# Kernel optimization log

Measured on AMD Instinct MI355X. Metric: run time of the kernel, lower is better.

## Reference

```python
import jax, jax.numpy as jnp
from jax import lax

D_MODEL = 1024
BATCH = 2
SEQ = 16384
DEPTH = 1

R_HEADS = 8
R_HEAD_DIM = 64
R_WIDTH = R_HEADS * R_HEAD_DIM
DECAY_LORA = 64
ICLR_LORA = 64
GATE_LORA = 160
LNX_EPS = 64e-5
R_COLS = 3 * R_WIDTH + DECAY_LORA + ICLR_LORA + GATE_LORA
N_Q_HEADS = 8
N_KV_HEADS = 2
GQA = N_Q_HEADS // N_KV_HEADS
HEAD_DIM = 64
N_WIDTH = N_Q_HEADS * HEAD_DIM
KV_WIDTH = N_KV_HEADS * HEAD_DIM
N_COLS = N_WIDTH + 6 * KV_WIDTH + 3 * N_Q_HEADS
CMP_BLOCK = 32
CMP_STRIDE = 16
CMP_HIDDEN = 256
SEL_BLOCK = 64
SEL_TOPK = 16
WINDOW = 512
Q_BLOCK = 128
ROPE_THETA = 500000.0
ROT_DIM = HEAD_DIM // 4
IN_COLS = R_COLS + N_COLS
MIX_WIDTH = R_WIDTH + N_WIDTH
D_FF = ((8 * D_MODEL + 3 * 256 - 1) // (3 * 256)) * 256
NORM_EPS = 1e-6
MASK = -1e30
FORCE = 1e6


def rms_norm(x, g):
    xf = x.astype(jnp.float32)
    y = xf * lax.rsqrt(jnp.mean(xf * xf, axis=-1, keepdims=True) + NORM_EPS)
    return (y * g.astype(jnp.float32)).astype(x.dtype)


def partial_rope(x, pos):
    half = ROT_DIM // 2
    inv_freq = jnp.power(jnp.float32(ROPE_THETA), -jnp.arange(half, dtype=jnp.float32) * 2.0 / ROT_DIM)
    ang = pos.astype(jnp.float32)[..., None] * inv_freq
    cos = jnp.cos(ang)[:, :, None, :]
    sin = jnp.sin(ang)[:, :, None, :]
    xf = x.astype(jnp.float32)
    x1 = xf[..., :half]
    x2 = xf[..., half:ROT_DIM]
    out = jnp.concatenate([x1 * cos - x2 * sin, x2 * cos + x1 * sin, xf[..., ROT_DIM:]], axis=-1)
    return out.astype(x.dtype)


def rwkv7_group(cols, mu_shift, w0, w2, a0, a2, g2, k_k, k_a, r_k, lnx_w, lnx_b):
    B, S, _ = cols.shape
    f32 = jnp.float32
    prev = jnp.pad(cols, ((0, 0), (1, 0), (0, 0)))[:, :-1]
    cols = cols + (prev - cols) * mu_shift
    o = 0
    r = cols[..., o:o + R_WIDTH]; o += R_WIDTH
    k = cols[..., o:o + R_WIDTH]; o += R_WIDTH
    v = cols[..., o:o + R_WIDTH]; o += R_WIDTH
    w_lat = cols[..., o:o + DECAY_LORA]; o += DECAY_LORA
    a_lat = cols[..., o:o + ICLR_LORA]; o += ICLR_LORA
    g_lat = cols[..., o:o + GATE_LORA]

    w = -jax.nn.softplus(-(w0 + jnp.tanh(w_lat) @ w2).astype(f32)) - 0.5
    decay = jnp.exp(-jnp.exp(w))
    a = jax.nn.sigmoid((a0 + a_lat @ a2).astype(f32))
    g = jax.nn.sigmoid(g_lat) @ g2
    kk = (k * k_k).astype(f32)
    k_mod = k.astype(f32) * (1.0 + (a - 1.0) * k_a.astype(f32))

    heads = lambda t: t.astype(f32).reshape(B, S, R_HEADS, R_HEAD_DIM)
    kk = heads(kk)
    kk = kk / jnp.maximum(jnp.sqrt(jnp.sum(kk * kk, axis=-1, keepdims=True)), 1e-12)
    rh, kh, vh, ah, wh = heads(r), heads(k_mod), heads(v), heads(a), heads(decay)

    def step(state, inp):
        r_t, w_t, k_t, v_t, an_t, b_t = inp
        sa = jnp.einsum('bhvk,bhk->bhv', state, an_t)
        state = state * w_t[:, :, None, :] + sa[..., None] * b_t[:, :, None, :] + v_t[..., None] * k_t[:, :, None, :]
        return state, jnp.einsum('bhvk,bhk->bhv', state, r_t)

    seq_first = lambda t: jnp.moveaxis(t, 1, 0)
    state0 = jnp.zeros((B, R_HEADS, R_HEAD_DIM, R_HEAD_DIM), f32)
    xs = (seq_first(rh), seq_first(wh), seq_first(kh), seq_first(vh), seq_first(-kk), seq_first(kk * ah))
    _, y = lax.scan(step, state0, xs)
    y = jnp.moveaxis(y, 0, 1)

    mean = jnp.mean(y, axis=-1, keepdims=True)
    var = jnp.mean(jnp.square(y - mean), axis=-1, keepdims=True)
    y = ((y - mean) * lax.rsqrt(var + LNX_EPS)).reshape(B, S, R_WIDTH) * lnx_w + lnx_b
    bonus = jnp.sum(rh * kh * r_k.astype(f32), axis=-1, keepdims=True) * vh
    y = (y + bonus.reshape(B, S, R_WIDTH)) * g
    return y.astype(cols.dtype)


def compress(t, pe, w1, b1, w2):
    B, Hk, S, D = t.shape
    n_blk = S // CMP_STRIDE
    n_sub = CMP_BLOCK // CMP_STRIDE
    n_cmp = n_blk - n_sub + 1
    blocks = t.reshape(B, Hk, n_blk, CMP_STRIDE, D)
    win = jnp.concatenate([blocks[:, :, i:i + n_cmp] for i in range(n_sub)], axis=3)
    win = (win + pe).reshape(B, Hk, n_cmp, CMP_BLOCK * D)
    return jax.nn.silu(win @ w1 + b1) @ w2


def nsa_group(cols, positions, pe_k, wk1, bk1, wk2, pe_v, wv1, bv1, wv2):
    B, S, _ = cols.shape
    f32 = jnp.float32
    scale = HEAD_DIM ** -0.5
    q = partial_rope(cols[..., :N_WIDTH].reshape(B, S, N_Q_HEADS, HEAD_DIM), positions)
    q = q.reshape(B, S, N_KV_HEADS, GQA, HEAD_DIM).transpose(0, 2, 3, 1, 4)

    def kv(i, rope):
        o = N_WIDTH + i * KV_WIDTH
        t = cols[..., o:o + KV_WIDTH].reshape(B, S, N_KV_HEADS, HEAD_DIM)
        if rope:
            t = partial_rope(t, positions)
        return t.transpose(0, 2, 1, 3)

    k_cmp, v_cmp = kv(0, False), kv(1, False)
    k_slc, v_slc = kv(2, True), kv(3, True)
    k_win, v_win = kv(4, True), kv(5, True)
    gates = jax.nn.sigmoid(cols[..., N_WIDTH + 6 * KV_WIDTH:].reshape(B, S, N_KV_HEADS, GQA, 3))
    gates = gates.transpose(0, 2, 3, 1, 4)

    kc = compress(k_cmp, pe_k, wk1, bk1, wk2)
    vc = compress(v_cmp, pe_v, wv1, bv1, wv2)
    n_cmp = kc.shape[2]
    pos_c = positions[:, CMP_BLOCK - 1::CMP_STRIDE][:, :n_cmp]
    kc = partial_rope(kc.transpose(0, 2, 1, 3), pos_c).transpose(0, 2, 1, 3)
    cmp_end = jnp.arange(n_cmp) * CMP_STRIDE + CMP_BLOCK - 1

    n_sel = S // SEL_BLOCK
    n_top = min(SEL_TOPK, n_sel)
    ks_blocks = k_slc.reshape(B, N_KV_HEADS, n_sel, SEL_BLOCK, HEAD_DIM)
    vs_blocks = v_slc.reshape(B, N_KV_HEADS, n_sel, SEL_BLOCK, HEAD_DIM)
    c_start = jnp.arange(n_cmp)[:, None] * CMP_STRIDE
    s_start = jnp.arange(n_sel)[None, :] * SEL_BLOCK
    cover = ((c_start < s_start + SEL_BLOCK) & (c_start + CMP_BLOCK > s_start)).astype(f32)
    sel_ids = jnp.arange(n_sel)
    bidx = jnp.arange(B)[:, None, None, None]
    hidx = jnp.arange(N_KV_HEADS)[None, :, None, None]

    kw_pad = jnp.pad(k_win, ((0, 0), (0, 0), (WINDOW, 0), (0, 0)))
    vw_pad = jnp.pad(v_win, ((0, 0), (0, 0), (WINDOW, 0), (0, 0)))

    def q_block(qb):
        start = qb * Q_BLOCK
        t = start + jnp.arange(Q_BLOCK)
        qq = lax.dynamic_slice_in_dim(q, start, Q_BLOCK, axis=3)
        gg = lax.dynamic_slice_in_dim(gates, start, Q_BLOCK, axis=3)

        s = jnp.einsum('bkgqd,bknd->bkgqn', qq, kc).astype(f32) * scale
        valid = cmp_end[None, :] <= t[:, None]
        p = jax.nn.softmax(jnp.where(valid, s, MASK), axis=-1)
        p = jnp.where(valid, p, 0.0)
        o_cmp = jnp.einsum('bkgqn,bknd->bkgqd', p.astype(vc.dtype), vc)

        imp = jnp.sum(p, axis=2) @ cover
        cur = t // SEL_BLOCK
        forced = (sel_ids[None] == 0) | (sel_ids[None] == cur[:, None]) | (sel_ids[None] == cur[:, None] - 1)
        score = jnp.where(forced, FORCE, jnp.where(sel_ids[None] <= cur[:, None], imp, MASK))
        _, idx = lax.top_k(score, n_top)
        k_sel = ks_blocks[bidx, hidx, idx]
        v_sel = vs_blocks[bidx, hidx, idx]
        tok = idx[..., None] * SEL_BLOCK + jnp.arange(SEL_BLOCK)
        valid = (tok <= t[:, None, None])[:, :, None]
        s = jnp.einsum('bkgqd,bkqjld->bkgqjl', qq, k_sel).astype(f32) * scale
        s = jnp.where(valid, s, MASK).reshape(B, N_KV_HEADS, GQA, Q_BLOCK, n_top * SEL_BLOCK)
        p = jax.nn.softmax(s, axis=-1).reshape(B, N_KV_HEADS, GQA, Q_BLOCK, n_top, SEL_BLOCK)
        o_sel = jnp.einsum('bkgqjl,bkqjld->bkgqd', p.astype(v_sel.dtype), v_sel)

        kw = lax.dynamic_slice_in_dim(kw_pad, start, WINDOW + Q_BLOCK, axis=2)
        vw = lax.dynamic_slice_in_dim(vw_pad, start, WINDOW + Q_BLOCK, axis=2)
        kpos = start - WINDOW + jnp.arange(WINDOW + Q_BLOCK)
        valid = (kpos[None] <= t[:, None]) & (kpos[None] > t[:, None] - WINDOW) & (kpos[None] >= 0)
        s = jnp.einsum('bkgqd,bksd->bkgqs', qq, kw).astype(f32) * scale
        p = jax.nn.softmax(jnp.where(valid, s, MASK), axis=-1)
        o_win = jnp.einsum('bkgqs,bksd->bkgqd', p.astype(vw.dtype), vw)

        o = gg[..., 0:1] * o_cmp + gg[..., 1:2] * o_sel + gg[..., 2:3] * o_win
        return o.astype(cols.dtype)

    out = lax.map(q_block, jnp.arange(S // Q_BLOCK))
    out = jnp.moveaxis(out, 0, 3).reshape(B, N_KV_HEADS, GQA, S, HEAD_DIM)
    return out.transpose(0, 3, 1, 2, 4).reshape(B, S, N_WIDTH)


def swiglu(x, w_gate, w_up, w_down):
    return (jax.nn.silu(x @ w_gate) * (x @ w_up)) @ w_down


def setup_inputs(seed: int = 0) -> dict:
    key = jax.random.key(seed)
    ks = iter(jax.random.split(key, 40))
    f32 = jnp.float32
    L = DEPTH
    nrm = lambda shape, s: jax.random.normal(next(ks), shape, f32) * s
    uni = lambda shape, lo, hi: jax.random.uniform(next(ks), shape, f32, lo, hi)
    x = nrm((BATCH, SEQ, D_MODEL), 1.0)
    positions = (jax.random.randint(next(ks), (BATCH, 1), 0, 4096, jnp.int32)
                 + jnp.arange(SEQ, dtype=jnp.int32)[None, :])
    return {
        "x": x,
        "positions": positions,
        "norm_mix": 1.0 + nrm((L, D_MODEL), 0.02),
        "w_in": nrm((L, D_MODEL, IN_COLS), D_MODEL ** -0.5),
        "mu_shift": uni((L, R_COLS), 0.0, 1.0),
        "w0": uni((L, R_WIDTH), -6.0, -1.0),
        "w2": nrm((L, DECAY_LORA, R_WIDTH), 0.1),
        "a0": nrm((L, R_WIDTH), 0.1),
        "a2": nrm((L, ICLR_LORA, R_WIDTH), 0.1),
        "g2": nrm((L, GATE_LORA, R_WIDTH), GATE_LORA ** -0.5),
        "k_k": 0.85 + nrm((L, R_WIDTH), 0.05),
        "k_a": 1.0 + nrm((L, R_WIDTH), 0.05),
        "r_k": nrm((L, R_HEADS, R_HEAD_DIM), 0.1),
        "lnx_w": 1.0 + nrm((L, R_WIDTH), 0.02),
        "lnx_b": nrm((L, R_WIDTH), 0.01),
        "pe_k": nrm((L, CMP_BLOCK, HEAD_DIM), 0.1),
        "wk1": nrm((L, CMP_BLOCK * HEAD_DIM, CMP_HIDDEN), (CMP_BLOCK * HEAD_DIM) ** -0.5),
        "bk1": nrm((L, CMP_HIDDEN), 0.01),
        "wk2": nrm((L, CMP_HIDDEN, HEAD_DIM), CMP_HIDDEN ** -0.5),
        "pe_v": nrm((L, CMP_BLOCK, HEAD_DIM), 0.1),
        "wv1": nrm((L, CMP_BLOCK * HEAD_DIM, CMP_HIDDEN), (CMP_BLOCK * HEAD_DIM) ** -0.5),
        "bv1": nrm((L, CMP_HIDDEN), 0.01),
        "wv2": nrm((L, CMP_HIDDEN, HEAD_DIM), CMP_HIDDEN ** -0.5),
        "w_out": nrm((L, MIX_WIDTH, D_MODEL), MIX_WIDTH ** -0.5),
        "norm_ffn": 1.0 + nrm((L, D_MODEL), 0.02),
        "w_gate": nrm((L, D_MODEL, D_FF), D_MODEL ** -0.5),
        "w_up": nrm((L, D_MODEL, D_FF), D_MODEL ** -0.5),
        "w_down": nrm((L, D_FF, D_MODEL), D_FF ** -0.5),
        "norm_final": 1.0 + nrm((D_MODEL,), 0.02),
    }

# ... rest of the reference not shown
```

## Files before the change

kernel.hip:

```cpp
#include <hip/hip_runtime.h>
#include <hip/hip_cooperative_groups.h>
#include <cstdio>
namespace cg = cooperative_groups;

#ifndef MK_SINGLE
#define MK_SINGLE 1
#endif

#define DI __device__ __forceinline__
typedef unsigned short bf16_t;
typedef short bf16x8 __attribute__((ext_vector_type(8)));
typedef float f32x16 __attribute__((ext_vector_type(16)));
typedef __bf16 bf2_t __attribute__((ext_vector_type(2)));
typedef float f2_t __attribute__((ext_vector_type(2)));

constexpr int T_ = 32768, S_ = 16384;
constexpr int PLD = 3200;
constexpr int QC = 1856, KVC = 2368, GC = 3136;
constexpr int DFF = 2816;
constexpr int NTHR = 256;
constexpr float QSC = 0.125f * 1.4426950408889634f;

#define MFMA32(a, b, c) __builtin_amdgcn_mfma_f32_32x32x16_bf16((a), (b), (c), 0, 0, 0)

// ... 462 lines not shown
                *(uint4*)kt = ra_; *(uint4*)(kt + 8) = rb_;
#pragma unroll
                for (int q = 2; q < 8; ++q) *(uint4*)(kt + q * 8) = *(const uint4*)(ptr + q * 8);
            }
        }
        {
            const bf16_t* ptr = p.proj + (size_t)gi * PLD + KVC + (sel ? 5 : 3) * 128 + hk * 64;
            bf16_t* vt = vtile + (size_t)((sel * 2 + hk) * 64) * 72 + tok;
            unpack8(*(const uint4*)ptr, a); unpack8(*(const uint4*)(ptr + 8), b);
#pragma unroll
            for (int e = 0; e < 8; ++e) { const float x1 = a[e], x2 = b[e]; a[e] = x1 * cc[e] - x2 * sn[e]; b[e] = x2 * cc[e] + x1 * sn[e]; }
#pragma unroll
            for (int e = 0; e < 8; ++e) { vt[e * 72] = f2bf(a[e]); vt[(8 + e) * 72] = f2bf(b[e]); }
#pragma unroll
            for (int q = 2; q < 8; ++q) {
                const uint4 u = *(const uint4*)(ptr + q * 8);
                const unsigned w[4] = {u.x, u.y, u.z, u.w};
#pragma unroll
                for (int e = 0; e < 4; ++e) { vt[(q * 8 + 2 * e) * 72] = (bf16_t)(w[e] & 0xffffu); vt[(q * 8 + 2 * e + 1) * 72] = (bf16_t)(w[e] >> 16); }
            }
        }
    }
    __syncthreads();
    const int b = tt0 >> 14, s0 = tt0 & (S_ - 1);
#pragma unroll
    for (int i = 0; i < 8; ++i) {
        const int c = tid + i * 256, grp = c >> 9, d = (c >> 3) & 63, ch = c & 7, sel = grp >> 1, hk = grp & 1;
        const uint4 u = *(const uint4*)&vtile[(size_t)(grp * 64 + d) * 72 + ch * 8];
        *(uint4*)(p.vT + ((size_t)((sel * 4 + b * 2 + hk) * 64 + d)) * S_ + s0 + ch * 8) = u;
    }
    const int blk = s0 >> 6;
#pragma unroll
    for (int i = 0; i < 4; ++i) {
        const int c = tid + i * 256, hk = c >> 9, g8 = (c >> 6) & 7, ln = c & 63, rr = ln & 31, hh = ln >> 5;
        const size_t dsto = ((size_t)(((b * 2 + hk) * 256 + blk) * 8 + g8) * 64 + ln) * 8;
        {
            const int mt = g8 >> 2, ks = g8 & 3;
            *(uint4*)(p.ksw + dsto) = *(const uint4*)&ktile[(size_t)(hk * 64 + mt * 32 + rr) * 72 + ks * 16 + hh * 8];
        }
        {
            const int mt = g8 >> 2, s2 = (g8 >> 1) & 1, dt = g8 & 1;
            const bf16_t* row = &vtile[(size_t)((0 * 2 + hk) * 64 + dt * 32 + rr) * 72 + mt * 32 + 16 * s2 + 4 * hh];
            const uint2 lo = *(const uint2*)row, hi = *(const uint2*)(row + 8);
            *(uint4*)(p.vsw + dsto) = make_uint4(lo.x, lo.y, hi.x, hi.y);
        }
    }
}

DI void cmp1_item(const P& p, const int it, char* smem) {
    const int kv = it >> 6, bhk = (it >> 4) & 3, mt = (it >> 1) & 7, nt = it & 1, b = bhk >> 1, hk = bhk & 1;
    AFCmp af{p.proj + (size_t)(b * S_) * PLD + KVC + kv * 128 + hk * 64};
    EpiHid ep{p.hid + (size_t)((kv * 4 + bhk) * 1024) * 256, p.b1p + kv * 256};
    gemm_tile<1>(af, p.w1T + (size_t)(kv * 256 + nt * 128) * 2048, 2048, mt * 128, nt * 128, ep, smem);
}
DI void cmp2_item(const P& p, const int it, char* smem) {
    const int kv = it >> 5, bhk = (it >> 3) & 3, mt = it & 7, b = bhk >> 1;
    AFPlain af{p.hid + (size_t)((kv * 4 + bhk) * 1024) * 256, 256};
    if (kv == 0) { EpiKc ep{p.kc + (size_t)bhk * 1024 * 64, p.cosT, p.sinT, b * S_}; gemm_tile<1>(af, p.wc2T, 256, mt * 128, 0, ep, smem); }
    else { EpiVc ep{p.vcT + (size_t)bhk * 64 * 1024, smem}; gemm_tile<1>(af, p.wc2T + 128 * 256, 256, mt * 128, 0, ep, smem); }
}
DI void phase2(const P& p, char* smem) {
    for (int it = blockIdx.x; it < 128 + 512 + 1024; it += gridDim.x) {
        if (it < 128) cmp1_item(p, it, smem);
        else if (it < 640) rope_item(p, it - 128, smem);
        else rwkv_prep(p, it - 640, smem);
    }
}
DI void phase3(const P& p, char* smem) {
    for (int it = blockIdx.x; it < 64; it += gridDim.x) cmp2_item(p, it, smem);
}

template <int CTRL> DI float dpp_add(float x) { return x + __int_as_float(__builtin_amdgcn_mov_dpp(__float_as_int(x), CTRL, 0xF, 0xF, true)); }
DI float red16(float x) { x = dpp_add<0xB1>(x); x = dpp_add<0x4E>(x); x = dpp_add<0x141>(x); x = dpp_add<0x140>(x); return x; }

DI void cvt_store(const uint4 u, const bool isom, float* d) {
    float f0 = bflo(u.x), f1 = bfhi(u.x), f2 = bflo(u.y), f3 = bfhi(u.y), f4 = bflo(u.z), f5 = bfhi(u.z), f6 = bflo(u.w), f7 = bfhi(u.w);
// ... 55 lines not shown
        uint4 ra0, ra1, ra2, ra3, ra4, ra5, rb0, rb1, rb2, rb3, rb4, rb5;
#define SLOAD(R, CH) { const bf16_t* sp_ = sbase + (size_t)(CH) * 6144 + (size_t)ht * 8; \
        R##0 = *(const uint4*)(sp_); R##1 = *(const uint4*)(sp_ + 1024); R##2 = *(const uint4*)(sp_ + 2048); R##3 = *(const uint4*)(sp_ + 3072); R##4 = *(const uint4*)(sp_ + 4096); R##5 = *(const uint4*)(sp_ + 5120); }
#define SSTORE(R, BI) { float* d_ = buf + (BI) * 6144 + ht * 8; const bool om_ = (ht % 48) < 8; \
        cvt_store(R##0, om_, d_); cvt_store(R##1, ((ht + 128) % 48) < 8, d_ + 1024); cvt_store(R##2, ((ht + 256) % 48) < 8, d_ + 2048); \
        cvt_store(R##3, ((ht + 384) % 48) < 8, d_ + 3072); cvt_store(R##4, ((ht + 512) % 48) < 8, d_ + 4096); cvt_store(R##5, ((ht + 640) % 48) < 8, d_ + 5120); }
#define YRED(C) { const float* ys_ = ysrc + ((C) & 1) * 2048; const float4 a_ = *(const float4*)ys_, b_ = *(const float4*)(ys_ + 4), c_ = *(const float4*)(ys_ + 8), d_ = *(const float4*)(ys_ + 12); \
        yout[(size_t)((C) * 16 + ystep) * 512] = ((a_.x + a_.y) + (a_.z + a_.w)) + ((b_.x + b_.y) + (b_.z + b_.w)) + ((c_.x + c_.y) + (c_.z + c_.w)) + ((d_.x + d_.y) + (d_.z + d_.w)); }
        SLOAD(ra, 1)
        for (int c = 0; c < 1024; c += 2) {
            if (c + 2 < 1024) SLOAD(rb, c + 2)
            SSTORE(ra, 1)
            if (c >= 1) YRED(c - 1)
            __syncthreads();
            if (c + 3 < 1024) SLOAD(ra, c + 3)
            if (c + 2 < 1024) SSTORE(rb, 0)
            YRED(c)
            __syncthreads();
        }
        YRED(1023)
#undef SLOAD
#undef SSTORE
#undef YRED
    }
}

struct AttnSmem {
    bf16_t k[64 * 72];
    bf16_t vt[64 * 68];
    float imp[32 * 256];
    unsigned selbits[32 * 8];
    unsigned wunion[4 * 8];
    unsigned bunion[8];
    int unit;
    int pad_[3];
    uint4 q[4 * 4 * 64];
};

#define ATTN_LOAD(KBASE, KSTRIDE, VTBASE, VTSTRIDE, NEEDV) { \
    rk0 = *(const uint4*)((KBASE) + (size_t)(tid >> 3) * (KSTRIDE) + (tid & 7) * 8); \
    rk1 = *(const uint4*)((KBASE) + (size_t)((tid >> 3) + 32) * (KSTRIDE) + (tid & 7) * 8); \
    if (NEEDV) { rv0 = *(const uint4*)((VTBASE) + (size_t)(tid >> 3) * (VTSTRIDE) + (tid & 7) * 8); \
                 rv1 = *(const uint4*)((VTBASE) + (size_t)((tid >> 3) + 32) * (VTSTRIDE) + (tid & 7) * 8); } }
#define ATTN_STORE(NEEDV) { \
    *(uint4*)&sm.k[(tid >> 3) * 72 + (tid & 7) * 8] = rk0; *(uint4*)&sm.k[((tid >> 3) + 32) * 72 + (tid & 7) * 8] = rk1; \
    if (NEEDV) { bf16_t* d0_ = &sm.vt[(tid >> 3) * 68 + (tid & 7) * 8]; bf16_t* d1_ = &sm.vt[((tid >> 3) + 32) * 68 + (tid & 7) * 8]; \
        *(uint2*)d0_ = make_uint2(rv0.x, rv0.y); *(uint2*)(d0_ + 4) = make_uint2(rv0.z, rv0.w); \
        *(uint2*)d1_ = make_uint2(rv1.x, rv1.y); *(uint2*)(d1_ + 4) = make_uint2(rv1.z, rv1.w); } }

template <int MODE, bool EM>
DI void attn_tile(AttnSmem& sm, const uint4* qs, f32x16 (&o)[2], float& m, float& l, const float inv_l, const int lo, const int hi, const bool lane_on,
                  const int lane, const int tokl, const int jbase) {
    const int rr = lane & 31, hh = lane >> 5;
    f32x16 s[2];
#pragma unroll
    for (int mt = 0; mt < 2; ++mt) {
#pragma unroll
        for (int i = 0; i < 16; ++i) s[mt][i] = 0.f;
#pragma unroll
        for (int ks = 0; ks < 4; ++ks) {
            const bf16x8 kf = *(const bf16x8*)&sm.k[(mt * 32 + rr) * 72 + ks * 16 + hh * 8];
            const bf16x8 qv = __builtin_bit_cast(bf16x8, qs[ks * 64]);
            s[mt] = MFMA32(kf, qv, s[mt]);
        }
        asm volatile("" ::: "memory");
    }
// ... 86 lines not shown
#define PIPE_STORES(S) { *(u32x4*)&sm.k[lr * 72 + lc] = S##k0; *(u32x4*)&sm.k[(lr + 32) * 72 + lc] = S##k1; \
        if (NEEDV) { bf16_t* d0_ = &sm.vt[lr * 68 + lc]; bf16_t* d1_ = &sm.vt[(lr + 32) * 68 + lc]; \
            *(uint2*)d0_ = make_uint2(S##v0.x, S##v0.y); *(uint2*)(d0_ + 4) = make_uint2(S##v0.z, S##v0.w); \
            *(uint2*)d1_ = make_uint2(S##v1.x, S##v1.y); *(uint2*)(d1_ + 4) = make_uint2(S##v1.z, S##v1.w); } }
    int jn = next(j);
    PIPE_LOADS(A, j)
    PIPE_LOADS(B, (jn >= 0 ? jn : j))
    while (true) {
        __syncthreads();
        PIPE_WAIT(A)
        PIPE_STORES(A)
        __syncthreads();
        const int jnn = jn >= 0 ? next(jn) : -1;
        PIPE_LOADS(A, (jnn >= 0 ? jnn : j))
        comp(j);
        if (jn < 0) break;
        __syncthreads();
        PIPE_WAIT(B)
        PIPE_STORES(B)
        __syncthreads();
        const int jnnn = jnn >= 0 ? next(jnn) : -1;
        PIPE_LOADS(B, (jnnn >= 0 ? jnnn : jn))
        comp(jn);
        if (jnn < 0) break;
        j = jnn; jn = jnnn;
    }
    asm volatile("s_waitcnt vmcnt(0)" : "+v"(Ak0), "+v"(Ak1), "+v"(Av0), "+v"(Av1), "+v"(Bk0), "+v"(Bk1), "+v"(Bv0), "+v"(Bv1));
#undef PIPE_LOADS
#undef PIPE_WAIT
#undef PIPE_STORES
}


template <bool EM>
DI void sel_scores(const u32x4 k0, const u32x4 k1, const u32x4 k2, const u32x4 k3, const u32x4 k4, const u32x4 k5, const u32x4 k6, const u32x4 k7,
                   const uint4* qs, float& l, const int lo, const int hi, const bool lane_on, const int lane,
                   u32x4& pf0, u32x4& pf1, u32x4& pf2, u32x4& pf3) {
    const int hh = lane >> 5;
    f32x16 s0, s1;
#pragma unroll
    for (int i = 0; i < 16; ++i) { s0[i] = 0.f; s1[i] = 0.f; }
    {
        const bf16x8 q0 = __builtin_bit_cast(bf16x8, qs[0]), q1 = __builtin_bit_cast(bf16x8, qs[64]), q2 = __builtin_bit_cast(bf16x8, qs[128]), q3 = __builtin_bit_cast(bf16x8, qs[192]);
        s0 = MFMA32(__builtin_bit_cast(bf16x8, k0), q0, s0); s1 = MFMA32(__builtin_bit_cast(bf16x8, k4), q0, s1);
        s0 = MFMA32(__builtin_bit_cast(bf16x8, k1), q1, s0); s1 = MFMA32(__builtin_bit_cast(bf16x8, k5), q1, s1);
        s0 = MFMA32(__builtin_bit_cast(bf16x8, k2), q2, s0); s1 = MFMA32(__builtin_bit_cast(bf16x8, k6), q2, s1);
        s0 = MFMA32(__builtin_bit_cast(bf16x8, k3), q3, s0); s1 = MFMA32(__builtin_bit_cast(bf16x8, k7), q3, s1);
    }
    float psum = 0.f;
    if (EM) {
        const int lo2 = lo - 4 * hh, hi2 = hi - 4 * hh;
#pragma unroll
        for (int i = 0; i < 16; ++i) {
            const int kc_ = (i & 3) + 8 * (i >> 2);
            float v = (kc_ >= lo2 && kc_ <= hi2) ? s0[i] : -1e30f;
            float w = (kc_ + 32 >= lo2 && kc_ + 32 <= hi2) ? s1[i] : -1e30f;
            v = __builtin_amdgcn_exp2f(v); w = __builtin_amdgcn_exp2f(w);
            s0[i] = v; s1[i] = w; psum += v + w;
        }
    } else {
        const float off = lane_on ? 0.f : -1e30f;
#pragma unroll
        for (int i = 0; i < 16; ++i) {
            const float v = __builtin_amdgcn_exp2f(s0[i] + off), w = __builtin_amdgcn_exp2f(s1[i] + off);
            s0[i] = v; s1[i] = w; psum += v + w;
        }
    }
    l += psum;
    pf0.x = pack2(s0[0], s0[1]); pf0.y = pack2(s0[2], s0[3]); pf0.z = pack2(s0[4], s0[5]); pf0.w = pack2(s0[6], s0[7]);
    pf1.x = pack2(s0[8], s0[9]); pf1.y = pack2(s0[10], s0[11]); pf1.z = pack2(s0[12], s0[13]); pf1.w = pack2(s0[14], s0[15]);
    pf2.x = pack2(s1[0], s1[1]); pf2.y = pack2(s1[2], s1[3]); pf2.z = pack2(s1[4], s1[5]); pf2.w = pack2(s1[6], s1[7]);
    pf3.x = pack2(s1[8], s1[9]); pf3.y = pack2(s1[10], s1[11]); pf3.z = pack2(s1[12], s1[13]); pf3.w = pack2(s1[14], s1[15]);
}
DI void sel_pv(const u32x4 v0, const u32x4 v1, const u32x4 v2, const u32x4 v3, const u32x4 v4, const u32x4 v5, const u32x4 v6, const u32x4 v7,
               const u32x4 pf0, const u32x4 pf1, const u32x4 pf2, const u32x4 pf3, f32x16 (&o)[2]) {
    o[0] = MFMA32(__builtin_bit_cast(bf16x8, v0), __builtin_bit_cast(bf16x8, pf0), o[0]); o[1] = MFMA32(__builtin_bit_cast(bf16x8, v1), __builtin_bit_cast(bf16x8, pf0), o[1]);
    o[0] = MFMA32(__builtin_bit_cast(bf16x8, v2), __builtin_bit_cast(bf16x8, pf1), o[0]); o[1] = MFMA32(__builtin_bit_cast(bf16x8, v3), __builtin_bit_cast(bf16x8, pf1), o[1]);
    o[0] = MFMA32(__builtin_bit_cast(bf16x8, v4), __builtin_bit_cast(bf16x8, pf2), o[0]); o[1] = MFMA32(__builtin_bit_cast(bf16x8, v5), __builtin_bit_cast(bf16x8, pf2), o[1]);
    o[0] = MFMA32(__builtin_bit_cast(bf16x8, v6), __builtin_bit_cast(bf16x8, pf3), o[0]); o[1] = MFMA32(__builtin_bit_cast(bf16x8, v7), __builtin_bit_cast(bf16x8, pf3), o[1]);
}

DI void attn_unit(const P& p, int u, char* smem) {
    AttnSmem& sm = *(AttnSmem*)smem;
    const int tid = tidx(), wave = tid >> 6, lane = tid & 63, rr = lane & 31, hh = lane >> 5;
    const int tile = 511 - (u >> 2), bhk = u & 3, b = bhk >> 1, hk = bhk & 1, t0 = tile * 32;
    const int tokl = wave * 8 + (rr >> 2), t = t0 + tokl, g = rr & 3, head = hk * 4 + g;
    const size_t tokg = (size_t)b * S_ + t;
    uint4* qs = &sm.q[wave * 256 + lane];
#pragma unroll
    for (int ks = 0; ks < 4; ++ks) qs[ks * 64] = *(const uint4*)(p.proj + tokg * PLD + QC + head * 64 + ks * 16 + hh * 8);
#define GATE(i) sigmoidf_(__uint_as_float((unsigned)p.proj[((size_t)b * S_ + t) * PLD + GC + head * 3 + (i)] << 16))
#pragma unroll
    for (int i = 0; i < 8; ++i) *(float4*)&sm.imp[(tid + i * 256) * 4] = make_float4(0.f, 0.f, 0.f, 0.f);
    sm.selbits[tid] = 0u;
    f32x16 o[2];
#pragma unroll
    for (int dt = 0; dt < 2; ++dt)
#pragma unroll
        for (int i = 0; i < 16; ++i) o[dt][i] = 0.f;
    float* park = &sm.imp[wave * 2048 + lane];
    const int ntc = (t0 >> 10) + 1;
    const int vmaxi = (t >= 31) ? ((t - 31) >> 4) : -1;
    const int twmin = t0 + wave * 8;
    const int wvmin = (twmin >= 31) ? ((twmin - 31) >> 4) : -1;
    const bf16_t* kcb = p.kc + (size_t)bhk * 1024 * 64;
    const bf16_t* vcb = p.vcT + (size_t)bhk * 64 * 1024;
    float m = -1e30f, l = 0.f;
    {
        auto nxt = [&](int j) -> int { return j + 1 < ntc ? j + 1 : -1; };
        auto kp = [&](int j) -> const bf16_t* { return kcb + (size_t)j * 64 * 64; };
        auto vp = [&](int j) -> const bf16_t* { return vcb + j * 64; };
        attn_pipe<false>(sm, tid, 0, nxt, kp, 64, vp, 1024, [&](int j) {
// ... 16 lines not shown
        if (cur <= 15) {
#pragma unroll
            for (int e = 0; e < 4; ++e) if (lane * 4 + e <= cur) nib |= 1u << e;
        } else {
            unsigned k0, k1, k2, k3;
            {
                const float4 iv = *(const float4*)(ip + lane * 4);
                const int j0 = lane * 4;
                k0 = (j0 >= 1 && j0 <= cur - 2) ? ((__float_as_uint(iv.x) & 0xFFFFFF00u) | (unsigned)(255 - j0)) : 0u;
                k1 = (j0 + 1 <= cur - 2) ? ((__float_as_uint(iv.y) & 0xFFFFFF00u) | (unsigned)(254 - j0)) : 0u;
                k2 = (j0 + 2 <= cur - 2) ? ((__float_as_uint(iv.z) & 0xFFFFFF00u) | (unsigned)(253 - j0)) : 0u;
                k3 = (j0 + 3 <= cur - 2) ? ((__float_as_uint(iv.w) & 0xFFFFFF00u) | (unsigned)(252 - j0)) : 0u;
#pragma unroll
                for (int e = 0; e < 4; ++e) { const int j = j0 + e; if (j == 0 || j == cur || j == cur - 1) nib |= 1u << e; }
            }
            for (int r = 0; r < 13; ++r) {
                unsigned lm = k0 > k1 ? k0 : k1; const unsigned lm2 = k2 > k3 ? k2 : k3; lm = lm > lm2 ? lm : lm2;
                const unsigned wm = wave_umax(lm);
                if (k0 == wm) { k0 = 0u; nib |= 1u; }
                if (k1 == wm) { k1 = 0u; nib |= 2u; }
                if (k2 == wm) { k2 = 0u; nib |= 4u; }
                if (k3 == wm) { k3 = 0u; nib |= 8u; }
            }
        }
        atomicOr(&sm.selbits[tl * 8 + (lane >> 3)], nib << ((lane & 7) * 4));
    }
    __syncthreads();
    if (tid < 32) {
        const int w = tid >> 3, d = tid & 7; unsigned uu = 0u;
#pragma unroll
        for (int k = 0; k < 8; ++k) uu |= sm.selbits[(w * 8 + k) * 8 + d];
        sm.wunion[w * 8 + d] = uu;
    }
    __syncthreads();
    if (tid < 8) sm.bunion[tid] = sm.wunion[tid] | sm.wunion[8 + tid] | sm.wunion[16 + tid] | sm.wunion[24 + tid];
    __syncthreads();
    {
        const float g0 = GATE(0);
#pragma unroll
        for (int dt = 0; dt < 2; ++dt)
#pragma unroll
            for (int i = 0; i < 16; ++i) { park[(dt * 16 + i) * 64] = g0 * o[dt][i]; o[dt][i] = 0.f; }
    }
    {
        const bf16_t* kb = p.proj + (size_t)(b * S_) * PLD + KVC + 2 * 128 + hk * 64;
        const bf16_t* vb = p.vT + (size_t)((0 * 4 + bhk) * 64) * S_;
        m = -1e30f; l = 0.f;
        (void)kb; (void)vb;
        auto nextw = [&](int j) -> int {
            ++j;
            while (j <= cur) {
                const unsigned w = sm.wunion[wave * 8 + (j >> 5)] >> (j & 31);
                if (w) { j += __ffs((int)w) - 1; return j <= cur ? j : -1; }
                j = (j | 31) + 1;
            }
            return -1;
        };
        const bf16_t* kswb = p.ksw + ((size_t)bhk * 256 * 512 + lane) * 8;
        const bf16_t* vswb = p.vsw + ((size_t)bhk * 256 * 512 + lane) * 8;
        u32x4 A0, A1, A2, A3, A4, A5, A6, A7, B0, B1, B2, B3, B4, B5, B6, B7, V0, V1, V2, V3, V4, V5, V6, V7, pf0, pf1, pf2, pf3;
#define SEL_LD8(R, BASE, JJ) { const bf16_t* b_ = (BASE) + (size_t)(JJ) * 4096; GLD16(R##0, b_); GLD16(R##1, b_ + 512); GLD16(R##2, b_ + 1024); GLD16(R##3, b_ + 1536); \
        GLD16(R##4, b_ + 2048); GLD16(R##5, b_ + 2560); GLD16(R##6, b_ + 3072); GLD16(R##7, b_ + 3584); }
#define SEL_WAIT8(R, N) asm volatile("s_waitcnt vmcnt(" #N ")" : "+v"(R##0), "+v"(R##1), "+v"(R##2), "+v"(R##3), "+v"(R##4), "+v"(R##5), "+v"(R##6), "+v"(R##7))
#define SEL_TILE(K, JJ) { \
        const int jj_ = (JJ); \
        const bool selme_ = (sm.selbits[tokl * 8 + (jj_ >> 5)] >> (jj_ & 31)) & 1u; \
        SEL_WAIT8(K, 16); \
        if (jj_ < cur) sel_scores<false>(K##0, K##1, K##2, K##3, K##4, K##5, K##6, K##7, qs, l, 0, 0, selme_, lane, pf0, pf1, pf2, pf3); \
        else sel_scores<true>(K##0, K##1, K##2, K##3, K##4, K##5, K##6, K##7, qs, l, 0, selme_ ? t - jj_ * 64 : -1, true, lane, pf0, pf1, pf2, pf3); \
        SEL_WAIT8(V, 8); \
        sel_pv(V0, V1, V2, V3, V4, V5, V6, V7, pf0, pf1, pf2, pf3, o); }
        int j = nextw(-1);
        if (j >= 0) {
            SEL_LD8(A, kswb, j)
            while (true) {
                const int jn = nextw(j);
                SEL_LD8(V, vswb, j)
                SEL_LD8(B, kswb, (jn >= 0 ? jn : j))
                SEL_TILE(A, j)
                if (jn < 0) break;
                const int jnn = nextw(jn);
                SEL_LD8(V, vswb, jn)
                SEL_LD8(A, kswb, (jnn >= 0 ? jnn : jn))
                SEL_TILE(B, jn)
                if (jnn < 0) break;
                j = jnn;
            }
            asm volatile("s_waitcnt vmcnt(0)" : "+v"(A0), "+v"(A1), "+v"(A2), "+v"(A3), "+v"(A4), "+v"(A5), "+v"(A6), "+v"(A7), "+v"(B0), "+v"(B1), "+v"(B2), "+v"(B3), "+v"(B4), "+v"(B5), "+v"(B6), "+v"(B7));
            asm volatile("s_waitcnt vmcnt(0)" : "+v"(V0), "+v"(V1), "+v"(V2), "+v"(V3), "+v"(V4), "+v"(V5), "+v"(V6), "+v"(V7));
        }
#undef SEL_LD8
#undef SEL_WAIT8
#undef SEL_TILE
        const float lt = l + __shfl_xor(l, 32);
        const float sc = lt > 0.f ? GATE(1) / lt : 0.f;
#pragma unroll
        for (int dt = 0; dt < 2; ++dt)
#pragma unroll
            for (int i = 0; i < 16; ++i) { park[(dt * 16 + i) * 64] += sc * o[dt][i]; o[dt][i] = 0.f; }
    }
    {
        const bf16_t* kb = p.proj + (size_t)(b * S_) * PLD + KVC + 4 * 128 + hk * 64;
        const bf16_t* vb = p.vT + (size_t)((1 * 4 + bhk) * 64) * S_;
        m = -1e30f; l = 0.f;
        const int jlo = (t0 >= 511) ? ((t0 - 511) >> 6) : 0, jhi = t0 >> 6;
        attn_pipe<true>(sm, tid, jlo, [&](int j) -> int { return j + 1 <= jhi ? j + 1 : -1; }, [&](int j) -> const bf16_t* { return kb + (size_t)j * 64 * PLD; }, PLD,
                        [&](int j) -> const bf16_t* { return vb + j * 64; }, S_, [&](int j) {
            if (j * 64 >= twmin + 7 - 511 && j * 64 + 63 <= twmin) attn_tile<1, false>(sm, qs, o, m, l, 0.f, 0, 0, true, lane, tokl, 0);
            else attn_tile<1, true>(sm, qs, o, m, l, 0.f, t - 511 - j * 64, t - j * 64, true, lane, tokl, 0);
        });
        const float lt = l + __shfl_xor(l, 32);
        const float sc = lt > 0.f ? GATE(2) / lt : 0.f;
#pragma unroll
        for (int dt = 0; dt < 2; ++dt)
#pragma unroll
            for (int i = 0; i < 16; ++i) o[dt][i] = park[(dt * 16 + i) * 64] + sc * o[dt][i];
    }
    bf16_t* mp = p.A + tokg * 1024 + 512 + head * 64;
#pragma unroll
    for (int dt = 0; dt < 2; ++dt)
#pragma unroll
        for (int jj = 0; jj < 4; ++jj) {
            uint2 ov; ov.x = pack2(o[dt][4 * jj], o[dt][4 * jj + 1]); ov.y = pack2(o[dt][4 * jj + 2], o[dt][4 * jj + 3]);
            *(uint2*)(mp + dt * 32 + jj * 8 + hh * 4) = ov;
        }
}

DI void phase4(const P& p, char* smem) {
    for (int su = blockIdx.x; su < 128; su += gridDim.x) scan_unit(p, su, smem);
    AttnSmem& sm = *(AttnSmem*)smem;
    while (true) {
        __syncthreads();
// ... 326 lines not shown
```

Baseline: 3.224 ms.

## Split selected-block attention into 16-query groups using 16x16 MFMA

The selected-block attention branch switches from 32x32x16 MFMA over all 32 query rows per wave to 16x16x32 MFMA over two 16-row groups. Each group iterates only over the union of blocks its own four tokens selected, tracked in a new per-group selection bitmask. The K/V swizzle written by the projection epilogue is changed to match the 16x16 operand layout. The aim is to skip KV blocks that only the other half of a wave's tokens selected. In exchange there are more loop iterations and per-group Q loads, and the partial outputs are accumulated into shared memory with a remapped index.

```diff
diff --git a/kernel.hip b/kernel.hip
--- a/kernel.hip
+++ b/kernel.hip
@@ -518,16 +518,17 @@
     const int blk = s0 >> 6;
 #pragma unroll
     for (int i = 0; i < 4; ++i) {
-        const int c = tid + i * 256, hk = c >> 9, g8 = (c >> 6) & 7, ln = c & 63, rr = ln & 31, hh = ln >> 5;
+        const int c = tid + i * 256, hk = c >> 9, g8 = (c >> 6) & 7, ln = c & 63;
         const size_t dsto = ((size_t)(((b * 2 + hk) * 256 + blk) * 8 + g8) * 64 + ln) * 8;
+        const int m16 = ln & 15, g4 = ln >> 4;
         {
-            const int mt = g8 >> 2, ks = g8 & 3;
-            *(uint4*)(p.ksw + dsto) = *(const uint4*)&ktile[(size_t)(hk * 64 + mt * 32 + rr) * 72 + ks * 16 + hh * 8];
+            const int kg = g8 >> 1, ks = g8 & 1;
+            *(uint4*)(p.ksw + dsto) = *(const uint4*)&ktile[(size_t)(hk * 64 + kg * 16 + m16) * 72 + ks * 32 + g4 * 8];
         }
         {
-            const int mt = g8 >> 2, s2 = (g8 >> 1) & 1, dt = g8 & 1;
-            const bf16_t* row = &vtile[(size_t)((0 * 2 + hk) * 64 + dt * 32 + rr) * 72 + mt * 32 + 16 * s2 + 4 * hh];
-            const uint2 lo = *(const uint2*)row, hi = *(const uint2*)(row + 8);
+            const int kk = g8 >> 2, dt = g8 & 3;
+            const bf16_t* row = &vtile[(size_t)((0 * 2 + hk) * 64 + dt * 16 + m16) * 72 + kk * 32 + 4 * g4];
+            const uint2 lo = *(const uint2*)row, hi = *(const uint2*)(row + 16);
             *(uint4*)(p.vsw + dsto) = make_uint4(lo.x, lo.y, hi.x, hi.y);
         }
     }
@@ -649,6 +650,7 @@
     unsigned selbits[32 * 8];
     unsigned wunion[4 * 8];
     unsigned bunion[8];
+    unsigned gunion[8 * 8];
     int unit;
     int pad_[3];
     uint4 q[4 * 4 * 64];
@@ -801,52 +803,49 @@
 }
 
 
+typedef float f32x4v __attribute__((ext_vector_type(4)));
+#define MFMA16(a, b, c) __builtin_amdgcn_mfma_f32_16x16x32_bf16((a), (b), (c), 0, 0, 0)
 template <bool EM>
-DI void sel_scores(const u32x4 k0, const u32x4 k1, const u32x4 k2, const u32x4 k3, const u32x4 k4, const u32x4 k5, const u32x4 k6, const u32x4 k7,
-                   const uint4* qs, float& l, const int lo, const int hi, const bool lane_on, const int lane,
-                   u32x4& pf0, u32x4& pf1, u32x4& pf2, u32x4& pf3) {
-    const int hh = lane >> 5;
-    f32x16 s0, s1;
-#pragma unroll
-    for (int i = 0; i < 16; ++i) { s0[i] = 0.f; s1[i] = 0.f; }
-    {
-        const bf16x8 q0 = __builtin_bit_cast(bf16x8, qs[0]), q1 = __builtin_bit_cast(bf16x8, qs[64]), q2 = __builtin_bit_cast(bf16x8, qs[128]), q3 = __builtin_bit_cast(bf16x8, qs[192]);
-        s0 = MFMA32(__builtin_bit_cast(bf16x8, k0), q0, s0); s1 = MFMA32(__builtin_bit_cast(bf16x8, k4), q0, s1);
-        s0 = MFMA32(__builtin_bit_cast(bf16x8, k1), q1, s0); s1 = MFMA32(__builtin_bit_cast(bf16x8, k5), q1, s1);
-        s0 = MFMA32(__builtin_bit_cast(bf16x8, k2), q2, s0); s1 = MFMA32(__builtin_bit_cast(bf16x8, k6), q2, s1);
-        s0 = MFMA32(__builtin_bit_cast(bf16x8, k3), q3, s0); s1 = MFMA32(__builtin_bit_cast(bf16x8, k7), q3, s1);
-    }
+DI void sel16_scores(const u32x4 k0, const u32x4 k1, const u32x4 k2, const u32x4 k3, const u32x4 k4, const u32x4 k5, const u32x4 k6, const u32x4 k7,
+                     const u32x4 q0, const u32x4 q1, float& l, const int hi, const bool lane_on, const int lane, u32x4& pf0, u32x4& pf1) {
+    const int g4 = lane >> 4;
+    const f32x4v z = {0.f, 0.f, 0.f, 0.f};
+    const bf16x8 qa = __builtin_bit_cast(bf16x8, q0), qb = __builtin_bit_cast(bf16x8, q1);
+    f32x4v a0 = MFMA16(__builtin_bit_cast(bf16x8, k0), qa, z); a0 = MFMA16(__builtin_bit_cast(bf16x8, k1), qb, a0);
+    f32x4v a1 = MFMA16(__builtin_bit_cast(bf16x8, k2), qa, z); a1 = MFMA16(__builtin_bit_cast(bf16x8, k3), qb, a1);
+    f32x4v a2 = MFMA16(__builtin_bit_cast(bf16x8, k4), qa, z); a2 = MFMA16(__builtin_bit_cast(bf16x8, k5), qb, a2);
+    f32x4v a3 = MFMA16(__builtin_bit_cast(bf16x8, k6), qa, z); a3 = MFMA16(__builtin_bit_cast(bf16x8, k7), qb, a3);
     float psum = 0.f;
     if (EM) {
-        const int lo2 = lo - 4 * hh, hi2 = hi - 4 * hh;
-#pragma unroll
-        for (int i = 0; i < 16; ++i) {
-            const int kc_ = (i & 3) + 8 * (i >> 2);
-            float v = (kc_ >= lo2 && kc_ <= hi2) ? s0[i] : -1e30f;
-            float w = (kc_ + 32 >= lo2 && kc_ + 32 <= hi2) ? s1[i] : -1e30f;
-            v = __builtin_amdgcn_exp2f(v); w = __builtin_amdgcn_exp2f(w);
-            s0[i] = v; s1[i] = w; psum += v + w;
+        const int hi2 = hi - 4 * g4;
+#pragma unroll
+        for (int r = 0; r < 4; ++r) {
+            a0[r] = __builtin_amdgcn_exp2f((r <= hi2) ? a0[r] : -1e30f);
+            a1[r] = __builtin_amdgcn_exp2f((16 + r <= hi2) ? a1[r] : -1e30f);
+            a2[r] = __builtin_amdgcn_exp2f((32 + r <= hi2) ? a2[r] : -1e30f);
+            a3[r] = __builtin_amdgcn_exp2f((48 + r <= hi2) ? a3[r] : -1e30f);
+            psum += (a0[r] + a1[r]) + (a2[r] + a3[r]);
         }
     } else {
         const float off = lane_on ? 0.f : -1e30f;
 #pragma unroll
-        for (int i = 0; i < 16; ++i) {
-            const float v = __builtin_amdgcn_exp2f(s0[i] + off), w = __builtin_amdgcn_exp2f(s1[i] + off);
-            s0[i] = v; s1[i] = w; psum += v + w;
+        for (int r = 0; r < 4; ++r) {
+            a0[r] = __builtin_amdgcn_exp2f(a0[r] + off); a1[r] = __builtin_amdgcn_exp2f(a1[r] + off);
+            a2[r] = __builtin_amdgcn_exp2f(a2[r] + off); a3[r] = __builtin_amdgcn_exp2f(a3[r] + off);
+            psum += (a0[r] + a1[r]) + (a2[r] + a3[r]);
         }
     }
     l += psum;
-    pf0.x = pack2(s0[0], s0[1]); pf0.y = pack2(s0[2], s0[3]); pf0.z = pack2(s0[4], s0[5]); pf0.w = pack2(s0[6], s0[7]);
-    pf1.x = pack2(s0[8], s0[9]); pf1.y = pack2(s0[10], s0[11]); pf1.z = pack2(s0[12], s0[13]); pf1.w = pack2(s0[14], s0[15]);
-    pf2.x = pack2(s1[0], s1[1]); pf2.y = pack2(s1[2], s1[3]); pf2.z = pack2(s1[4], s1[5]); pf2.w = pack2(s1[6], s1[7]);
-    pf3.x = pack2(s1[8], s1[9]); pf3.y = pack2(s1[10], s1[11]); pf3.z = pack2(s1[12], s1[13]); pf3.w = pack2(s1[14], s1[15]);
-}
-DI void sel_pv(const u32x4 v0, const u32x4 v1, const u32x4 v2, const u32x4 v3, const u32x4 v4, const u32x4 v5, const u32x4 v6, const u32x4 v7,
-               const u32x4 pf0, const u32x4 pf1, const u32x4 pf2, const u32x4 pf3, f32x16 (&o)[2]) {
-    o[0] = MFMA32(__builtin_bit_cast(bf16x8, v0), __builtin_bit_cast(bf16x8, pf0), o[0]); o[1] = MFMA32(__builtin_bit_cast(bf16x8, v1), __builtin_bit_cast(bf16x8, pf0), o[1]);
-    o[0] = MFMA32(__builtin_bit_cast(bf16x8, v2), __builtin_bit_cast(bf16x8, pf1), o[0]); o[1] = MFMA32(__builtin_bit_cast(bf16x8, v3), __builtin_bit_cast(bf16x8, pf1), o[1]);
-    o[0] = MFMA32(__builtin_bit_cast(bf16x8, v4), __builtin_bit_cast(bf16x8, pf2), o[0]); o[1] = MFMA32(__builtin_bit_cast(bf16x8, v5), __builtin_bit_cast(bf16x8, pf2), o[1]);
-    o[0] = MFMA32(__builtin_bit_cast(bf16x8, v6), __builtin_bit_cast(bf16x8, pf3), o[0]); o[1] = MFMA32(__builtin_bit_cast(bf16x8, v7), __builtin_bit_cast(bf16x8, pf3), o[1]);
+    pf0.x = pack2(a0[0], a0[1]); pf0.y = pack2(a0[2], a0[3]); pf0.z = pack2(a1[0], a1[1]); pf0.w = pack2(a1[2], a1[3]);
+    pf1.x = pack2(a2[0], a2[1]); pf1.y = pack2(a2[2], a2[3]); pf1.z = pack2(a3[0], a3[1]); pf1.w = pack2(a3[2], a3[3]);
+}
+DI void sel16_pv(const u32x4 v0, const u32x4 v1, const u32x4 v2, const u32x4 v3, const u32x4 v4, const u32x4 v5, const u32x4 v6, const u32x4 v7,
+                 const u32x4 pf0, const u32x4 pf1, f32x4v& o0, f32x4v& o1, f32x4v& o2, f32x4v& o3) {
+    const bf16x8 pa = __builtin_bit_cast(bf16x8, pf0), pb = __builtin_bit_cast(bf16x8, pf1);
+    o0 = MFMA16(__builtin_bit_cast(bf16x8, v0), pa, o0); o1 = MFMA16(__builtin_bit_cast(bf16x8, v1), pa, o1);
+    o2 = MFMA16(__builtin_bit_cast(bf16x8, v2), pa, o2); o3 = MFMA16(__builtin_bit_cast(bf16x8, v3), pa, o3);
+    o0 = MFMA16(__builtin_bit_cast(bf16x8, v4), pb, o0); o1 = MFMA16(__builtin_bit_cast(bf16x8, v5), pb, o1);
+    o2 = MFMA16(__builtin_bit_cast(bf16x8, v6), pb, o2); o3 = MFMA16(__builtin_bit_cast(bf16x8, v7), pb, o3);
 }
 
 DI void attn_unit(const P& p, int u, char* smem) {
@@ -929,6 +928,12 @@
         for (int k = 0; k < 8; ++k) uu |= sm.selbits[(w * 8 + k) * 8 + d];
         sm.wunion[w * 8 + d] = uu;
     }
+    if (tid < 64) {
+        const int wg = tid >> 3, d = tid & 7; unsigned uu = 0u;
+#pragma unroll
+        for (int k = 0; k < 4; ++k) uu |= sm.selbits[(wg * 4 + k) * 8 + d];
+        sm.gunion[wg * 8 + d] = uu;
+    }
     __syncthreads();
     if (tid < 8) sm.bunion[tid] = sm.wunion[tid] | sm.wunion[8 + tid] | sm.wunion[16 + tid] | sm.wunion[24 + tid];
     __syncthreads();
@@ -943,58 +948,76 @@
         const bf16_t* kb = p.proj + (size_t)(b * S_) * PLD + KVC + 2 * 128 + hk * 64;
         const bf16_t* vb = p.vT + (size_t)((0 * 4 + bhk) * 64) * S_;
         m = -1e30f; l = 0.f;
-        (void)kb; (void)vb;
-        auto nextw = [&](int j) -> int {
-            ++j;
-            while (j <= cur) {
-                const unsigned w = sm.wunion[wave * 8 + (j >> 5)] >> (j & 31);
-                if (w) { j += __ffs((int)w) - 1; return j <= cur ? j : -1; }
-                j = (j | 31) + 1;
-            }
-            return -1;
-        };
+        (void)kb; (void)vb; (void)m; (void)l;
         const bf16_t* kswb = p.ksw + ((size_t)bhk * 256 * 512 + lane) * 8;
         const bf16_t* vswb = p.vsw + ((size_t)bhk * 256 * 512 + lane) * 8;
-        u32x4 A0, A1, A2, A3, A4, A5, A6, A7, B0, B1, B2, B3, B4, B5, B6, B7, V0, V1, V2, V3, V4, V5, V6, V7, pf0, pf1, pf2, pf3;
+        float* pbase = &sm.imp[wave * 2048];
+        const int q16 = lane & 15, g4 = lane >> 4;
+#pragma unroll 1
+        for (int grp = 0; grp < 2; ++grp) {
+            const int tokl16 = wave * 8 + grp * 4 + (q16 >> 2), t16 = t0 + tokl16, head16 = hk * 4 + (q16 & 3);
+            const bf16_t* qrow = p.proj + ((size_t)b * S_ + t16) * PLD;
+            const u32x4 qf0 = *(const u32x4*)(qrow + QC + head16 * 64 + g4 * 8), qf1 = *(const u32x4*)(qrow + QC + head16 * 64 + 32 + g4 * 8);
+            const unsigned* gu = &sm.gunion[(wave * 2 + grp) * 8];
+            auto nextg = [&](int j) -> int {
+                ++j;
+                while (j <= cur) {
+                    const unsigned w = gu[j >> 5] >> (j & 31);
+                    if (w) { j += __ffs((int)w) - 1; return j <= cur ? j : -1; }
+                    j = (j | 31) + 1;
+                }
+                return -1;
+            };
+            f32x4v od0 = {0.f, 0.f, 0.f, 0.f}, od1 = od0, od2 = od0, od3 = od0;
+            float lg = 0.f;
+            u32x4 A0, A1, A2, A3, A4, A5, A6, A7, B0, B1, B2, B3, B4, B5, B6, B7, V0, V1, V2, V3, V4, V5, V6, V7, pf0, pf1;
 #define SEL_LD8(R, BASE, JJ) { const bf16_t* b_ = (BASE) + (size_t)(JJ) * 4096; GLD16(R##0, b_); GLD16(R##1, b_ + 512); GLD16(R##2, b_ + 1024); GLD16(R##3, b_ + 1536); \
-        GLD16(R##4, b_ + 2048); GLD16(R##5, b_ + 2560); GLD16(R##6, b_ + 3072); GLD16(R##7, b_ + 3584); }
+            GLD16(R##4, b_ + 2048); GLD16(R##5, b_ + 2560); GLD16(R##6, b_ + 3072); GLD16(R##7, b_ + 3584); }
 #define SEL_WAIT8(R, N) asm volatile("s_waitcnt vmcnt(" #N ")" : "+v"(R##0), "+v"(R##1), "+v"(R##2), "+v"(R##3), "+v"(R##4), "+v"(R##5), "+v"(R##6), "+v"(R##7))
 #define SEL_TILE(K, JJ) { \
-        const int jj_ = (JJ); \
-        const bool selme_ = (sm.selbits[tokl * 8 + (jj_ >> 5)] >> (jj_ & 31)) & 1u; \
-        SEL_WAIT8(K, 16); \
-        if (jj_ < cur) sel_scores<false>(K##0, K##1, K##2, K##3, K##4, K##5, K##6, K##7, qs, l, 0, 0, selme_, lane, pf0, pf1, pf2, pf3); \
-        else sel_scores<true>(K##0, K##1, K##2, K##3, K##4, K##5, K##6, K##7, qs, l, 0, selme_ ? t - jj_ * 64 : -1, true, lane, pf0, pf1, pf2, pf3); \
-        SEL_WAIT8(V, 8); \
-        sel_pv(V0, V1, V2, V3, V4, V5, V6, V7, pf0, pf1, pf2, pf3, o); }
-        int j = nextw(-1);
-        if (j >= 0) {
-            SEL_LD8(A, kswb, j)
-            while (true) {
-                const int jn = nextw(j);
-                SEL_LD8(V, vswb, j)
-                SEL_LD8(B, kswb, (jn >= 0 ? jn : j))
-                SEL_TILE(A, j)
-                if (jn < 0) break;
-                const int jnn = nextw(jn);
-                SEL_LD8(V, vswb, jn)
-                SEL_LD8(A, kswb, (jnn >= 0 ? jnn : jn))
-                SEL_TILE(B, jn)
-                if (jnn < 0) break;
-                j = jnn;
-            }
-            asm volatile("s_waitcnt vmcnt(0)" : "+v"(A0), "+v"(A1), "+v"(A2), "+v"(A3), "+v"(A4), "+v"(A5), "+v"(A6), "+v"(A7), "+v"(B0), "+v"(B1), "+v"(B2), "+v"(B3), "+v"(B4), "+v"(B5), "+v"(B6), "+v"(B7));
-            asm volatile("s_waitcnt vmcnt(0)" : "+v"(V0), "+v"(V1), "+v"(V2), "+v"(V3), "+v"(V4), "+v"(V5), "+v"(V6), "+v"(V7));
-        }
+            const int jj_ = (JJ); \
+            const bool selme_ = (sm.selbits[tokl16 * 8 + (jj_ >> 5)] >> (jj_ & 31)) & 1u; \
+            SEL_WAIT8(K, 16); \
+            if (jj_ < cur) sel16_scores<false>(K##0, K##1, K##2, K##3, K##4, K##5, K##6, K##7, qf0, qf1, lg, 0, selme_, lane, pf0, pf1); \
+            else sel16_scores<true>(K##0, K##1, K##2, K##3, K##4, K##5, K##6, K##7, qf0, qf1, lg, selme_ ? t16 - jj_ * 64 : -1, true, lane, pf0, pf1); \
+            SEL_WAIT8(V, 8); \
+            sel16_pv(V0, V1, V2, V3, V4, V5, V6, V7, pf0, pf1, od0, od1, od2, od3); }
+            int j = nextg(-1);
+            if (j >= 0) {
+                SEL_LD8(A, kswb, j)
+                while (true) {
+                    const int jn = nextg(j);
+                    SEL_LD8(V, vswb, j)
+                    SEL_LD8(B, kswb, (jn >= 0 ? jn : j))
+                    SEL_TILE(A, j)
+                    if (jn < 0) break;
+                    const int jnn = nextg(jn);
+                    SEL_LD8(V, vswb, jn)
+                    SEL_LD8(A, kswb, (jnn >= 0 ? jnn : jn))
+                    SEL_TILE(B, jn)
+                    if (jnn < 0) break;
+                    j = jnn;
+                }
+                asm volatile("s_waitcnt vmcnt(0)" : "+v"(A0), "+v"(A1), "+v"(A2), "+v"(A3), "+v"(A4), "+v"(A5), "+v"(A6), "+v"(A7), "+v"(B0), "+v"(B1), "+v"(B2), "+v"(B3), "+v"(B4), "+v"(B5), "+v"(B6), "+v"(B7));
+                asm volatile("s_waitcnt vmcnt(0)" : "+v"(V0), "+v"(V1), "+v"(V2), "+v"(V3), "+v"(V4), "+v"(V5), "+v"(V6), "+v"(V7));
+            }
 #undef SEL_LD8
 #undef SEL_WAIT8
 #undef SEL_TILE
-        const float lt = l + __shfl_xor(l, 32);
-        const float sc = lt > 0.f ? GATE(1) / lt : 0.f;
-#pragma unroll
-        for (int dt = 0; dt < 2; ++dt)
-#pragma unroll
-            for (int i = 0; i < 16; ++i) { park[(dt * 16 + i) * 64] += sc * o[dt][i]; o[dt][i] = 0.f; }
+            float lt = lg + __shfl_xor(lg, 16); lt += __shfl_xor(lt, 32);
+            const float g1 = sigmoidf_(__uint_as_float((unsigned)qrow[GC + head16 * 3 + 1] << 16));
+            const float sc = lt > 0.f ? g1 / lt : 0.f;
+            const int r32 = grp * 16 + q16, hh32 = g4 & 1;
+#pragma unroll
+            for (int dt = 0; dt < 4; ++dt) {
+                const f32x4v ov = dt == 0 ? od0 : (dt == 1 ? od1 : (dt == 2 ? od2 : od3));
+#pragma unroll
+                for (int r = 0; r < 4; ++r) {
+                    const int i32 = r + 4 * ((dt & 1) * 2 + (g4 >> 1));
+                    pbase[((dt >> 1) * 16 + i32) * 64 + r32 + 32 * hh32] += sc * ov[r];
+                }
+            }
+        }
     }
     {
         const bf16_t* kb = p.proj + (size_t)(b * S_) * PLD + KVC + 4 * 128 + hk * 64;
```

Result: no change. 3.162 ms (-1.9%).
